# Kernel optimization log

Hardware: AMD Instinct MI355X
Metric: run time of the kernel (lower is better)

## Reference

```python
"""One inference step (prompt group + sample group, shared weights) of a gated-parallel hybrid decoder trunk.

Per layer (DEPTH layers, all weights carry a leading DEPTH axis):
  mod = silu(c) @ w_ada + b_ada -> (shift1, scale1, gate1, shift2, scale2, gate2), each (B, D_MODEL)
  Token-mixing sub-layer on h = RMSNorm(x)*(1+scale1)+shift1:
    z = h @ w_in   (single combined input projection, columns split as
        [conf_value D_CONF | conf_glu_gate D_CONF | rnn_x D_RNN | rnn_gate D_RNN | merge_gate_A D_MODEL | merge_gate_B D_MODEL])
    A: Conformer conv module: GLU -> causal depthwise conv (width 31) -> LayerNorm over channels -> swish -> w_conf_out
    B: Hawk RG-LRU: causal depthwise conv (width 4) -> block-diagonal gates r_t, i_t ->
       h_t = a_t*h_{t-1} + sqrt(1-a_t^2)*(i_t*x_t), a_t = sigmoid(L)^(8 r_t) -> * gelu(rnn_gate) -> w_rnn_out
    merged = sigmoid(merge_gate_A)*A + sigmoid(merge_gate_B)*B ; x += gate1 * (merged @ w_out)
  Channel-mixing sub-layer on h = RMSNorm(x)*(1+scale2)+shift2:
    u = h @ w_up (B,T,2*D_FF) -> causal depthwise conv (width 3) -> gelu(gate half) * value half -> w_down ; x += gate2 * ffn
Final RMSNorm.

Inputs:
  x_prompt (BATCH, SEQ, D_MODEL), x_sample (DEC_BATCH, DEC_SEQ, D_MODEL)
  state_conf_conv (DEPTH, DEC_BATCH, CONF_K-1, D_CONF)   last GLU-output rows fed to the width-31 conv
  state_rnn_conv  (DEPTH, DEC_BATCH, RNN_K-1, D_RNN)     last rnn_x rows fed to the width-4 conv
  state_rnn_h     (DEPTH, DEC_BATCH, D_RNN)              RG-LRU hidden state
  state_ffn_conv  (DEPTH, DEC_BATCH, FFN_K-1, 2*D_FF)    last up-projected rows fed to the width-3 conv
  c_prompt (BATCH, D_MODEL), c_sample (DEC_BATCH, D_MODEL), then weights.
Output tuple:
  (y_prompt (BATCH, SEQ, D_MODEL), y_sample (DEC_BATCH, DEC_SEQ, D_MODEL),
   new_conf_conv_prompt (DEPTH, BATCH, CONF_K-1, D_CONF), new_rnn_conv_prompt (DEPTH, BATCH, RNN_K-1, D_RNN),
   new_rnn_h_prompt (DEPTH, BATCH, D_RNN), new_ffn_conv_prompt (DEPTH, BATCH, FFN_K-1, 2*D_FF),
   new_conf_conv_sample (DEPTH, DEC_BATCH, CONF_K-1, D_CONF), new_rnn_conv_sample (DEPTH, DEC_BATCH, RNN_K-1, D_RNN),
   new_rnn_h_sample (DEPTH, DEC_BATCH, D_RNN), new_ffn_conv_sample (DEPTH, DEC_BATCH, FFN_K-1, 2*D_FF))
"""
import jax, jax.numpy as jnp
from jax import lax

D_MODEL = 1024
BATCH = 8
SEQ = 2048
DEPTH = 1
DEC_BATCH = 128
DEC_SEQ = 8

D_CONF = D_MODEL
CONF_K = 31
D_RNN = 5 * D_MODEL // 4
RNN_BLOCKS = 8
RNN_BLK = D_RNN // RNN_BLOCKS
RNN_K = 4
LRU_C = 8.0
D_FF = 3 * D_MODEL
FFN_K = 3
N_MOD = 6
EPS = 1e-6
IN_SPLITS = [D_CONF, 2 * D_CONF, 2 * D_CONF + D_RNN, 2 * D_CONF + 2 * D_RNN, 2 * D_CONF + 2 * D_RNN + D_MODEL]
D_IN = 2 * D_CONF + 2 * D_RNN + 2 * D_MODEL


def _rmsnorm(x, g):
    xf = x.astype(jnp.float32)
    y = xf * lax.rsqrt(jnp.mean(xf * xf, axis=-1, keepdims=True) + EPS) * g.astype(jnp.float32)
    return y.astype(x.dtype)


def _layernorm(x, g, b):
    xf = x.astype(jnp.float32)
    mu = jnp.mean(xf, axis=-1, keepdims=True)
    var = jnp.mean(jnp.square(xf - mu), axis=-1, keepdims=True)
    y = (xf - mu) * lax.rsqrt(var + EPS) * g.astype(jnp.float32) + b.astype(jnp.float32)
    return y.astype(x.dtype)


def _causal_dwconv(buf, u, w, b):
    """buf (B,K-1,C) past inputs, u (B,T,C), w (K,C), b (C,) -> (out (B,T,C), new buf (B,K-1,C))."""
    k = w.shape[0]
    t = u.shape[1]
    full = jnp.concatenate([buf.astype(u.dtype), u], axis=1)
    out = full[:, 0:t] * w[0]
    for j in range(1, k):
        out = out + full[:, j:j + t] * w[j]
    return out + b, full[:, t:]


def _linear_scan(a, bx, h0):
    """h_t = a_t * h_{t-1} + bx_t over positions. a, bx (B,T,C) f32; h0 (B,C) f32."""
    def step(h, ab):
        a_t, b_t = ab
        h = a_t * h + b_t
        return h, h
    h_last, hs = lax.scan(step, h0, (jnp.swapaxes(a, 0, 1), jnp.swapaxes(bx, 0, 1)))
    return jnp.swapaxes(hs, 0, 1), h_last


def _layer(x, c, conf_buf, rconv_buf, h0, ffn_buf, p):
    bsz, t, _ = x.shape
    mod = jax.nn.silu(c) @ p["w_ada"] + p["b_ada"]
    shift1, scale1, gate1, shift2, scale2, gate2 = [m[:, None, :] for m in jnp.split(mod, N_MOD, axis=-1)]

    h = _rmsnorm(x, p["g_norm1"]) * (1 + scale1) + shift1
    z = h @ p["w_in"]
    conf_v, conf_g, rnn_x, rnn_gate, mg_a, mg_b = jnp.split(z, IN_SPLITS, axis=-1)

    u = conf_v * jax.nn.sigmoid(conf_g)
    u, new_conf_buf = _causal_dwconv(conf_buf, u, p["w_conf_dw"], p["b_conf_dw"])
    u = jax.nn.silu(_layernorm(u, p["g_conf_ln"], p["b_conf_ln"]))
    y_a = u @ p["w_conf_out"]

    xr, new_rconv_buf = _causal_dwconv(rconv_buf, rnn_x, p["w_rnn_conv"], p["b_rnn_conv"])
    xb = xr.reshape(bsz, t, RNN_BLOCKS, RNN_BLK)
    r = jax.nn.sigmoid((jnp.einsum("btgi,gij->btgj", xb, p["w_rg"]).reshape(bsz, t, D_RNN) + p["b_rg"]).astype(jnp.float32))
    ig = jax.nn.sigmoid((jnp.einsum("btgi,gij->btgj", xb, p["w_ig"]).reshape(bsz, t, D_RNN) + p["b_ig"]).astype(jnp.float32))
    log_a = -LRU_C * r * jax.nn.softplus(-p["lru_lambda"].astype(jnp.float32))
    a = jnp.exp(log_a)
    mult = jnp.sqrt(-jnp.expm1(2.0 * log_a))
    bx = mult * ig * xr.astype(jnp.float32)
    hs, h_last = _linear_scan(a, bx, h0.astype(jnp.float32))
    y_b = (hs.astype(x.dtype) * jax.nn.gelu(rnn_gate)) @ p["w_rnn_out"]

    merged = jax.nn.sigmoid(mg_a) * y_a + jax.nn.sigmoid(mg_b) * y_b
    x = x + gate1 * (merged @ p["w_out"])

    h = _rmsnorm(x, p["g_norm2"]) * (1 + scale2) + shift2
    up = h @ p["w_up"]
    up, new_ffn_buf = _causal_dwconv(ffn_buf, up, p["w_ffn_dw"], p["b_ffn_dw"])
    g, v = jnp.split(up, 2, axis=-1)
    x = x + gate2 * ((jax.nn.gelu(g) * v) @ p["w_down"])
    return x, new_conf_buf, new_rconv_buf, h_last.astype(x.dtype), new_ffn_buf


def setup_inputs(seed: int = 0) -> dict:
    key = jax.random.key(seed)
    ks = jax.random.split(key, 40)
    f32 = jnp.float32
    nrm = lambda k, shape, scale: jax.random.normal(k, shape, f32) * scale
    L = DEPTH
    u_a = jax.random.uniform(ks[0], (L, D_RNN), f32, 0.9, 0.999)
    s = u_a ** (1.0 / LRU_C)
    lru_lambda = jnp.log(s / (1.0 - s))
    return {
        "x_prompt": nrm(ks[1], (BATCH, SEQ, D_MODEL), 1.0),
        "x_sample": nrm(ks[2], (DEC_BATCH, DEC_SEQ, D_MODEL), 1.0),
        "state_conf_conv": nrm(ks[3], (L, DEC_BATCH, CONF_K - 1, D_CONF), 0.5),
        "state_rnn_conv": nrm(ks[4], (L, DEC_BATCH, RNN_K - 1, D_RNN), 0.5),
        "state_rnn_h": nrm(ks[5], (L, DEC_BATCH, D_RNN), 0.5),
        "state_ffn_conv": nrm(ks[6], (L, DEC_BATCH, FFN_K - 1, 2 * D_FF), 0.5),
        "c_prompt": nrm(ks[7], (BATCH, D_MODEL), 1.0),
        "c_sample": nrm(ks[8], (DEC_BATCH, D_MODEL), 1.0),
        "w_ada": nrm(ks[9], (L, D_MODEL, N_MOD * D_MODEL), 0.5 * D_MODEL ** -0.5),
        "b_ada": nrm(ks[10], (L, N_MOD * D_MODEL), 0.02),
        "g_norm1": 1.0 + nrm(ks[11], (L, D_MODEL), 0.02),
        "w_in": nrm(ks[12], (L, D_MODEL, D_IN), D_MODEL ** -0.5),
        "w_conf_dw": nrm(ks[13], (L, CONF_K, D_CONF), CONF_K ** -0.5),
        "b_conf_dw": nrm(ks[14], (L, D_CONF), 0.02),
        "g_conf_ln": 1.0 + nrm(ks[15], (L, D_CONF), 0.02),
        "b_conf_ln": nrm(ks[16], (L, D_CONF), 0.02),
        "w_conf_out": nrm(ks[17], (L, D_CONF, D_MODEL), D_CONF ** -0.5),
        "w_rnn_conv": nrm(ks[18], (L, RNN_K, D_RNN), RNN_K ** -0.5),
        "b_rnn_conv": nrm(ks[19], (L, D_RNN), 0.02),
        "w_rg": nrm(ks[20], (L, RNN_BLOCKS, RNN_BLK, RNN_BLK), RNN_BLK ** -0.5),
        "b_rg": nrm(ks[21], (L, D_RNN), 0.02),
        "w_ig": nrm(ks[22], (L, RNN_BLOCKS, RNN_BLK, RNN_BLK), RNN_BLK ** -0.5),
        "b_ig": nrm(ks[23], (L, D_RNN), 0.02),
        "lru_lambda": lru_lambda,
        "w_rnn_out": nrm(ks[24], (L, D_RNN, D_MODEL), D_RNN ** -0.5),
        "w_out": nrm(ks[25], (L, D_MODEL, D_MODEL), D_MODEL ** -0.5),
        "g_norm2": 1.0 + nrm(ks[26], (L, D_MODEL), 0.02),
        "w_up": nrm(ks[27], (L, D_MODEL, 2 * D_FF), D_MODEL ** -0.5),
        "w_ffn_dw": nrm(ks[28], (L, FFN_K, 2 * D_FF), FFN_K ** -0.5),
        "b_ffn_dw": nrm(ks[29], (L, 2 * D_FF), 0.02),
        "w_down": nrm(ks[30], (L, D_FF, D_MODEL), D_FF ** -0.5),
        "g_final": 1.0 + nrm(ks[31], (D_MODEL,), 0.02),
    }


def reference(x_prompt, x_sample, state_conf_conv, state_rnn_conv, state_rnn_h, state_ffn_conv,
              c_prompt, c_sample, w_ada, b_ada, g_norm1, w_in, w_conf_dw, b_conf_dw, g_conf_ln,
              b_conf_ln, w_conf_out, w_rnn_conv, b_rnn_conv, w_rg, b_rg, w_ig, b_ig, lru_lambda,
              w_rnn_out, w_out, g_norm2, w_up, w_ffn_dw, b_ffn_dw, w_down, g_final):
    bp = x_prompt.shape[0]
    dt = x_prompt.dtype
    xp, xs = x_prompt, x_sample
    conf_p, rconv_p, h_p, ffn_p = [], [], [], []
    conf_s, rconv_s, h_s, ffn_s = [], [], [], []
    for l in range(DEPTH):
        p = {"w_ada": w_ada[l], "b_ada": b_ada[l], "g_norm1": g_norm1[l], "w_in": w_in[l],
             "w_conf_dw": w_conf_dw[l], "b_conf_dw": b_conf_dw[l], "g_conf_ln": g_conf_ln[l],
             "b_conf_ln": b_conf_ln[l], "w_conf_out": w_conf_out[l], "w_rnn_conv": w_rnn_conv[l],
             "b_rnn_conv": b_rnn_conv[l], "w_rg": w_rg[l], "b_rg": b_rg[l], "w_ig": w_ig[l],
             "b_ig": b_ig[l], "lru_lambda": lru_lambda[l], "w_rnn_out": w_rnn_out[l],
             "w_out": w_out[l], "g_norm2": g_norm2[l], "w_up": w_up[l], "w_ffn_dw": w_ffn_dw[l],
             "b_ffn_dw": b_ffn_dw[l], "w_down": w_down[l]}
        xp, cb, rb, hl, fb = _layer(
            xp, c_prompt,
            jnp.zeros((bp, CONF_K - 1, D_CONF), dt), jnp.zeros((bp, RNN_K - 1, D_RNN), dt),
            jnp.zeros((bp, D_RNN), dt), jnp.zeros((bp, FFN_K - 1, 2 * D_FF), dt), p)
        conf_p.append(cb); rconv_p.append(rb); h_p.append(hl); ffn_p.append(fb)
        xs, cb, rb, hl, fb = _layer(
            xs, c_sample, state_conf_conv[l], state_rnn_conv[l], state_rnn_h[l], state_ffn_conv[l], p)
        conf_s.append(cb); rconv_s.append(rb); h_s.append(hl); ffn_s.append(fb)
    y_prompt = _rmsnorm(xp, g_final)
    y_sample = _rmsnorm(xs, g_final)
    return (y_prompt, y_sample,
            jnp.stack(conf_p), jnp.stack(rconv_p), jnp.stack(h_p), jnp.stack(ffn_p),
            jnp.stack(conf_s), jnp.stack(rconv_s), jnp.stack(h_s), jnp.stack(ffn_s))
```

## Files before the change

kernel.hip:

```cpp
#include <hip/hip_runtime.h>
#include <hip/hip_cooperative_groups.h>
#include <cstdio>
namespace cg = cooperative_groups;

#define LAS __attribute__((address_space(3)))
typedef unsigned short bf16_t;
typedef short bf16x8 __attribute__((ext_vector_type(8)));
typedef float f32x4 __attribute__((ext_vector_type(4)));
typedef float f32x2 __attribute__((ext_vector_type(2)));
typedef unsigned u32x4 __attribute__((ext_vector_type(4)));
typedef unsigned u32x2 __attribute__((ext_vector_type(2)));

constexpr int MP = 16384, MS = 1024, MT = MP + MS;
constexpr int DM = 1024, DC = 1024, DR = 1280, DFF = 3072, DIN = 6656, NMOD = 6144, NBATCH = 136;
constexpr int SEQ = 2048, DSEQ = 8;
constexpr float EPS = 1e-6f;
constexpr int NTHREADS = 512, NWAVES = 8;
#ifndef REP_PHASE
#define REP_PHASE -1
#endif
#define REPS(k) ((REP_PHASE == (k)) ? 2 : 1)

constexpr size_t A1K = (size_t)MT * 1024 * 2, A1280 = (size_t)MT * 1280 * 2;
constexpr size_t WS_WIN = 0;
// ... 380 lines not shown
#pragma unroll
            for (int ai = 0; ai < 2; ++ai)
#pragma unroll
                for (int bj = 0; bj < 2; ++bj)
#pragma unroll
                    for (int n = 0; n < 2; ++n)
                        *(LAS f32x4*)(exch + (size_t)(((((2 * ai + wr) * 2 + (fr - 14)) * 2 + bj) * 128 + cl + 4 * n) * 4)) = acc[ai][bj][3][n];
        }
        if (wr == 0 && fr < 2) {
#pragma unroll
            for (int bj = 0; bj < 2; ++bj)
#pragma unroll
                for (int n = 0; n < 2; ++n) *(f32x4*)(upa + ((size_t)(u.pm * 2 + fr)) * 6144 + bj * 3072 + u.pn * 128 + cl + 4 * n) = acc[0][bj][0][n];
        }
        if (wr == 1 && fr >= 14) {
#pragma unroll
            for (int bj = 0; bj < 2; ++bj)
#pragma unroll
                for (int n = 0; n < 2; ++n) {
                    *(f32x4*)(upb + ((size_t)(u.pm * 2 + fr - 14)) * 6144 + bj * 3072 + u.pn * 128 + cl + 4 * n) = acc[1][bj][3][n];
                    if ((u.pm & 7) == 7) *(f32x4*)(out + O_FFN_P + ((size_t)((u.pm >> 3) * 2 + fr - 14)) * 6144 + bj * 3072 + u.pn * 128 + cl + 4 * n) = acc[1][bj][3][n];
                }
        }
        *cwd = cwv;
        asm volatile("s_waitcnt lgkmcnt(0)" ::: "memory");
        __builtin_amdgcn_s_barrier(); __builtin_amdgcn_s_barrier();
        asm volatile("" ::: "memory");
        conv_prompt(acc, u, wr, wc, fr, fq);
    }
};

__device__ __forceinline__ void transpose_item(const float* W, int K, int N, bf16_t* WT, int k0, int n0, int nd0, LAS float* scr, int lane) {
#pragma unroll 8
    for (int i = 0; i < 32; ++i) { const int kk = 2 * i + (lane >> 5); scr[kk * 33 + (lane & 31)] = W[(size_t)(k0 + kk) * N + n0 + (lane & 31)]; }
    LDS_FENCE();
    const int c = lane & 7;
#pragma unroll
    for (int j = 0; j < 4; ++j) { const int n = (lane >> 3) + 8 * j; const LAS float* s = scr + (8 * c) * 33 + n;
        u32x4 o; o.x = pk_bf16(s[0 * 33], s[1 * 33]); o.y = pk_bf16(s[2 * 33], s[3 * 33]); o.z = pk_bf16(s[4 * 33], s[5 * 33]); o.w = pk_bf16(s[6 * 33], s[7 * 33]);
        *(u32x4*)(WT + (size_t)(nd0 + n) * K + k0 + 8 * c) = o; }
    LDS_FENCE();
}
__device__ __forceinline__ int perm_in(int n) { if (n >= 2048) return n; const int bj = n >> 10, rem = n & 1023; return 256 * (rem >> 7) + 128 * bj + (rem & 127); }
__device__ __forceinline__ int perm_up(int n) { const int bj = n >= 3072 ? 1 : 0, rem = n - bj * 3072; return 256 * (rem >> 7) + 128 * bj + (rem & 127); }

__device__ __forceinline__ void split8(const float (&v)[8], bf16x8& hi, bf16x8& lo) {
    unsigned h[4], l[4];
#pragma unroll
    for (int i = 0; i < 4; ++i) { h[i] = pk_bf16(v[2 * i], v[2 * i + 1]); l[i] = pk_bf16(v[2 * i] - bf_lo(h[i]), v[2 * i + 1] - bf_hi(h[i])); }
    u32x4 H = {h[0], h[1], h[2], h[3]}, L = {l[0], l[1], l[2], l[3]};
    hi = __builtin_bit_cast(bf16x8, H); lo = __builtin_bit_cast(bf16x8, L);
}

constexpr int TI0 = (1024 / 64) * (DIN / 32), TI1 = TI0 + (1024 / 64) * (1024 / 32), TI2 = TI1 + (1280 / 64) * (1024 / 32), TI3 = TI2 + (1024 / 64) * (1024 / 32),
              TI4 = TI3 + (1024 / 64) * (6144 / 32), TI5 = TI4 + (3072 / 64) * (1024 / 32);
__device__ __forceinline__ void weight_transposes(const Params& P, LAS unsigned char* lds, int lo, int hi, int rot) {
    const int tid = opaque_tid(), lane = tid & 63, wave = tid >> 6;
    unsigned char* ws = P.ws;
    LAS float* scr = (LAS float*)(lds + wave * 8448);
    const int G = gridDim.x, gw = ((blockIdx.x + rot) % G) * NWAVES + wave, NGW = G * NWAVES;
    for (int it = lo + gw; it < hi; it += NGW) {
        const float* W; int K, N, loc, pm; bf16_t* WT;
        if (it < TI0) { W = P.in[11]; K = 1024; N = DIN; WT = (bf16_t*)(ws + WS_WIN); loc = it; pm = 1; }
        else if (it < TI1) { W = P.in[16]; K = 1024; N = 1024; WT = (bf16_t*)(ws + WS_WCA); loc = it - TI0; pm = 0; }
        else if (it < TI2) { W = P.in[24]; K = 1280; N = 1024; WT = (bf16_t*)(ws + WS_WRB); loc = it - TI1; pm = 0; }
        else if (it < TI3) { W = P.in[25]; K = 1024; N = 1024; WT = (bf16_t*)(ws + WS_WO); loc = it - TI2; pm = 0; }
        else if (it < TI4) { W = P.in[27]; K = 1024; N = 6144; WT = (bf16_t*)(ws + WS_WUP); loc = it - TI3; pm = 2; }
        else { W = P.in[30]; K = 3072; N = 1024; WT = (bf16_t*)(ws + WS_WDN); loc = it - TI4; pm = 0; }
        const int nblk = N / 32, kb = loc / nblk, nb = loc % nblk, n0 = nb * 32;
        const int nd0 = pm == 1 ? perm_in(n0) : (pm == 2 ? perm_up(n0) : n0);
        transpose_item(W, K, N, WT, kb * 64, n0, nd0, scr, lane);
    }
}

__device__ __forceinline__ void phase0(const Params& P, LAS unsigned char* lds) {
    const int tid = opaque_tid(), lane = tid & 63, wave = tid >> 6, G = gridDim.x, bid = blockIdx.x;
    unsigned char* ws = P.ws;
    weight_transposes(P, lds, 0, TI0, 0);
    {
        const int gt = bid * NTHREADS + tid, NT = G * NTHREADS;
        bf16_t* wrg = (bf16_t*)(ws + WS_WRG); bf16_t* wig = (bf16_t*)(ws + WS_WIG);
        for (int e = gt; e < 8 * 160 * 160; e += NT) { const int g = e / 25600, rem = e % 25600, j = rem / 160, i = rem % 160;
            const size_t src = (size_t)g * 25600 + (size_t)i * 160 + j;
            wrg[e] = (bf16_t)(pk_bf16(P.in[19][src], 0.f) & 0xffffu); wig[e] = (bf16_t)(pk_bf16(P.in[21][src], 0.f) & 0xffffu); }
        for (int e = gt; e < 1280; e += NT) ((float*)(ws + WS_SP8))[e] = 8.0f * log1pf(expf(-P.in[23][e]));
        for (int e = gt; e < 144 * 128; e += NT) { const int row = e >> 7, k8 = (e & 127) * 8;
            float av[8];
#pragma unroll
            for (int i = 0; i < 8; ++i) av[i] = 0.f;
            if (row < NBATCH) { const float* cp = (row < 8) ? P.in[6] + (size_t)row * 1024 : P.in[7] + (size_t)(row - 8) * 1024;
                const f32x4 c0 = *(const f32x4*)(cp + k8), c1 = *(const f32x4*)(cp + k8 + 4);
#pragma unroll
                for (int i = 0; i < 4; ++i) { av[i] = siluf_(c0[i]); av[4 + i] = siluf_(c1[i]); } }
            bf16x8 hi, lo; split8(av, hi, lo);
            *(bf16x8*)((bf16_t*)(ws + WS_SCH) + (size_t)row * 1024 + k8) = hi; *(bf16x8*)((bf16_t*)(ws + WS_SCL) + (size_t)row * 1024 + k8) = lo; }
        const f32x4* st = (const f32x4*)P.in[2]; f32x4* dst = (f32x4*)(P.out + O_CONF_S);
        for (int e = gt; e < 128 * 22 * 256; e += NT) { const int b = e / (22 * 256), rem = e % (22 * 256), i = rem / 256, c4 = rem % 256;
            dst[((size_t)b * 30 + i) * 256 + c4] = st[((size_t)b * 30 + i + 8) * 256 + c4]; }
    }
}
__device__ __forceinline__ void phase0_mod(const Params& P, LAS unsigned char* lds) {
    const int tid = opaque_tid(), lane = tid & 63, wave = tid >> 6, G = gridDim.x, bid = blockIdx.x;
    unsigned char* ws = P.ws;
    {
        const int fr = lane & 15, fq = lane >> 4;
        LAS float* red = (LAS float*)lds;
        const float* wada = P.in[8]; const float* bada = P.in[9];
        const bf16_t* sch = (const bf16_t*)(ws + WS_SCH); const bf16_t* scl = (const bf16_t*)(ws + WS_SCL);
        float* mod = (float*)(ws + WS_MOD);
        for (int task = bid; task < NMOD / 32; task += G) {
            const int n0 = task * 32, kbase = wave * 128;
            f32x4 acc[2][9];
#pragma unroll
            for (int t = 0; t < 2; ++t)
#pragma unroll
                for (int i = 0; i < 9; ++i) acc[t][i] = (f32x4){0.f, 0.f, 0.f, 0.f};
#pragma unroll 1
            for (int ks = 0; ks < 4; ++ks) {
                const int k0 = kbase + ks * 32 + fq * 8;
                float bv0[8], bv1[8];
#pragma unroll
                for (int i = 0; i < 8; ++i) { bv0[i] = wada[(size_t)(k0 + i) * NMOD + n0 + fr]; bv1[i] = wada[(size_t)(k0 + i) * NMOD + n0 + 16 + fr]; }
                bf16x8 ah[9], al[9];
#pragma unroll
                for (int rt = 0; rt < 9; ++rt) { ah[rt] = *(const bf16x8*)(sch + (size_t)(rt * 16 + fr) * 1024 + k0); al[rt] = *(const bf16x8*)(scl + (size_t)(rt * 16 + fr) * 1024 + k0); }
                bf16x8 bh0, bl0, bh1, bl1; split8(bv0, bh0, bl0); split8(bv1, bh1, bl1);
#pragma unroll
                for (int rt = 0; rt < 9; ++rt) {
                    acc[0][rt] = __builtin_amdgcn_mfma_f32_16x16x32_bf16(ah[rt], bh0, acc[0][rt], 0, 0, 0);
                    acc[0][rt] = __builtin_amdgcn_mfma_f32_16x16x32_bf16(al[rt], bh0, acc[0][rt], 0, 0, 0);
                    acc[0][rt] = __builtin_amdgcn_mfma_f32_16x16x32_bf16(ah[rt], bl0, acc[0][rt], 0, 0, 0);
                    acc[1][rt] = __builtin_amdgcn_mfma_f32_16x16x32_bf16(ah[rt], bh1, acc[1][rt], 0, 0, 0);
                    acc[1][rt] = __builtin_amdgcn_mfma_f32_16x16x32_bf16(al[rt], bh1, acc[1][rt], 0, 0, 0);
                    acc[1][rt] = __builtin_amdgcn_mfma_f32_16x16x32_bf16(ah[rt], bl1, acc[1][rt], 0, 0, 0);
                }
            }
#pragma unroll
            for (int t = 0; t < 2; ++t) {
#pragma unroll
                for (int rt = 0; rt < 9; ++rt)
#pragma unroll
                    for (int j = 0; j < 4; ++j) red[(wave * 144 + rt * 16 + fq * 4 + j) * 16 + fr] = acc[t][rt][j];
                __syncthreads();
                for (int idx = tid; idx < NBATCH * 16; idx += NTHREADS) { const int row = idx >> 4, col = idx & 15;
                    float s = bada[n0 + t * 16 + col];
#pragma unroll
                    for (int w = 0; w < 8; ++w) s += red[(w * 144 + row) * 16 + col];
                    mod[(size_t)row * NMOD + n0 + t * 16 + col] = s; }
                __syncthreads();
            }
        }
    }
    weight_transposes(P, lds, TI0, TI5, 64);
}

template <int MODE>
__device__ __forceinline__ void phase_norm(const float* xp, const float* xs, const bf16_t* xb, const float* g, const float* mod, int shift_off, int scale_off, bf16_t* dst, float* ydst) {
    const int tid = opaque_tid(), lane = tid & 63, wave = tid >> 6;
    const int gw = blockIdx.x * NWAVES + wave, NGW = gridDim.x * NWAVES;
    for (int row0 = gw; row0 < MT; row0 += 2 * NGW) {
        f32x4 v[2][4], gv[4], sc[2][4], sh[2][4];
        int rows[2]; rows[0] = row0; rows[1] = (row0 + NGW < MT) ? row0 + NGW : row0;
#pragma unroll
        for (int j = 0; j < 4; ++j) gv[j] = *(const f32x4*)(g + 4 * lane + 256 * j);
#pragma unroll
        for (int t = 0; t < 2; ++t) {
            const int row = rows[t];
            if (MODE == 0) { const float* xr = (row < MP) ? xp + (size_t)row * 1024 : xs + (size_t)(row - MP) * 1024;
#pragma unroll
                for (int j = 0; j < 4; ++j) v[t][j] = *(const f32x4*)(xr + 4 * lane + 256 * j); }
            else {
#pragma unroll
                for (int j = 0; j < 4; ++j) { const u32x2 w = *(const u32x2*)(xb + (size_t)row * 1024 + 4 * lane + 256 * j); v[t][j] = (f32x4){bf_lo(w.x), bf_hi(w.x), bf_lo(w.y), bf_hi(w.y)}; } }
            if (MODE != 2) { const float* mp = mod + (size_t)batch_of_row(row) * NMOD;
#pragma unroll
                for (int j = 0; j < 4; ++j) { sc[t][j] = *(const f32x4*)(mp + scale_off + 4 * lane + 256 * j); sh[t][j] = *(const f32x4*)(mp + shift_off + 4 * lane + 256 * j); } }
        }
#pragma unroll
        for (int t = 0; t < 2; ++t) {
            const int row = rows[t];
            float ss = 0.f;
#pragma unroll
            for (int j = 0; j < 4; ++j) ss += v[t][j][0] * v[t][j][0] + v[t][j][1] * v[t][j][1] + v[t][j][2] * v[t][j][2] + v[t][j][3] * v[t][j][3];
            const float rstd = rsqrtf(wave_sum(ss) * (1.0f / 1024.0f) + EPS);
#pragma unroll
            for (int j = 0; j < 4; ++j) {
                const int c = 4 * lane + 256 * j;
                if (MODE == 2) { *(f32x4*)(ydst + (size_t)row * 1024 + c) = v[t][j] * rstd * gv[j]; }
                else {
                    f32x4 o;
#pragma unroll
                    for (int i = 0; i < 4; ++i) o[i] = v[t][j][i] * rstd * gv[j][i] * (1.0f + sc[t][j][i]) + sh[t][j][i];
                    u32x2 w; w.x = pk_bf16(o[0], o[1]); w.y = pk_bf16(o[2], o[3]);
                    *(u32x2*)(dst + (size_t)row * 1024 + c) = w;
                }
            }
        }
    }
}

constexpr int RB_RAW = 0, RB_XRB = 21504, RB_SA = 43008, RB_SB = 84992, RB_CAR = 126976;
__device__ __forceinline__ float neg_expm1(float x) {
    const float p = -x * (1.0f + x * (0.5f + x * (0.16666667f + x * (0.041666668f + x * (0.008333334f + x * 0.0013888889f)))));
    return (x > -0.25f) ? p : 1.0f - __expf(x);
}
struct RgPre { u32x4 v[3]; float cst; };
// ... 118 lines not shown
            const int lr0 = sg == 0 ? 0 : (sg == 1 ? 22 : 43), lr1 = sg == 0 ? 22 : (sg == 1 ? 43 : 64);
            float h = 0.f, pr = 1.f;
            float av[22], bv[22];
#pragma unroll
            for (int i = 0; i < 22; ++i) { const int lr = (lr0 + i < lr1) ? lr0 + i : lr1 - 1; av[i] = SA[lr * 164 + ch]; bv[i] = SB[lr * 164 + ch]; }
#pragma unroll
            for (int i = 0; i < 22; ++i) { if (lr0 + i < lr1) { h = av[i] * h + bv[i]; pr *= av[i]; } bv[i] = h; av[i] = pr; }
#pragma unroll
            for (int i = 0; i < 22; ++i) { if (lr0 + i < lr1) { SB[(lr0 + i) * 164 + ch] = bv[i]; SA[(lr0 + i) * 164 + ch] = av[i]; } }
            CAR[sg * 160 + ch] = h; CAR[480 + sg * 160 + ch] = pr;
        } else {
            const int s0 = sg * 3, s1 = (s0 + 3 < 8) ? s0 + 3 : 8;
            for (int s = s0; s < s1; ++s) {
                float h = P.in[4][(size_t)(sb0 + s) * 1280 + chg];
#pragma unroll
                for (int t = 0; t < 8; ++t) { const int lr = s * 8 + t; h = SA[lr * 164 + ch] * h + SB[lr * 164 + ch]; SB[lr * 164 + ch] = h; }
                P.out[O_H_S + (size_t)(sb0 + s) * 1280 + chg] = h;
            }
        }
    }
    __syncthreads();
    if (!sample && tid < 160) {
        const float h0 = CAR[tid], h1 = CAR[160 + tid], h2 = CAR[320 + tid], p0 = CAR[480 + tid], p1 = CAR[640 + tid], p2 = CAR[800 + tid];
        const float c1 = h0, c2 = h1 + p1 * c1;
        ((float*)(ws + WS_HL))[((size_t)b * 32 + c) * 1280 + g * 160 + tid] = h2 + p2 * c2;
        ((float*)(ws + WS_PL))[((size_t)b * 32 + c) * 1280 + g * 160 + tid] = p0 * p1 * p2;
    }
#pragma unroll
    for (int u = 0; u < 3; ++u) { const int idx = u * NTHREADS + tid; if (idx >= 64 * 20) break; const int lr = idx / 20, ch = (idx % 20) * 8;
        const size_t off = (size_t)(r0 + lr) * 1280 + g * 160 + ch;
        const u32x4 gw = gpre[u];
        const float gv[8] = {bf_lo(gw.x), bf_hi(gw.x), bf_lo(gw.y), bf_hi(gw.y), bf_lo(gw.z), bf_hi(gw.z), bf_lo(gw.w), bf_hi(gw.w)};
        f32x4 h0 = *(const LAS f32x4*)(SB + lr * 164 + ch), h1 = *(const LAS f32x4*)(SB + lr * 164 + ch + 4);
        if (!sample) {
            f32x4 p0 = *(const LAS f32x4*)(SA + lr * 164 + ch), p1 = *(const LAS f32x4*)(SA + lr * 164 + ch + 4);
            if (lr >= 22) {
                const int sg = lr >= 43 ? 2 : 1;
#pragma unroll
                for (int k = 0; k < 2; ++k) {
                    const f32x4 e0 = *(const LAS f32x4*)(CAR + ch + 4 * k), q0 = *(const LAS f32x4*)(CAR + 480 + ch + 4 * k);
                    f32x4 cin = e0, qin = q0;
                    if (sg == 2) { const f32x4 e1 = *(const LAS f32x4*)(CAR + 160 + ch + 4 * k), q1 = *(const LAS f32x4*)(CAR + 640 + ch + 4 * k); cin = e1 + q1 * e0; qin = q0 * q1; }
                    if (k == 0) { h0 = h0 + p0 * cin; p0 = p0 * qin; } else { h1 = h1 + p1 * cin; p1 = p1 * qin; }
                }
            }
            u32x4 o2; o2.x = pk_bf16(p0[0] * gv[0], p0[1] * gv[1]); o2.y = pk_bf16(p0[2] * gv[2], p0[3] * gv[3]); o2.z = pk_bf16(p1[0] * gv[4], p1[1] * gv[5]); o2.w = pk_bf16(p1[2] * gv[6], p1[3] * gv[7]);
            *(u32x4*)(pg + off) = o2;
        }
        u32x4 o; o.x = pk_bf16(h0[0] * gv[0], h0[1] * gv[1]); o.y = pk_bf16(h0[2] * gv[2], h0[3] * gv[3]); o.z = pk_bf16(h1[0] * gv[4], h1[1] * gv[5]); o.w = pk_bf16(h1[2] * gv[6], h1[3] * gv[7]);
        *(u32x4*)(gghg + off) = o; }
    __syncthreads();
}

template <int R>
__device__ __forceinline__ void conf_task(const Params& P, LAS unsigned char* lds, int r0, int t0, int sb, bool sample, const f32x2 (&w)[31], f32x2 bias) {
    const int tid = opaque_tid(), lane = tid & 63, wave = tid >> 6;
    const bf16_t* uglu = (const bf16_t*)(P.ws + WS_S1);
    bf16_t* ua = (bf16_t*)(P.ws + WS_S0);
    LAS bf16_t* ST = (LAS bf16_t*)lds;
    {
        constexpr int NCH = (R + 30) * 128, PER = (NCH + NTHREADS - 1) / NTHREADS, NB = PER / 2;
#pragma unroll
        for (int h = 0; h < 2; ++h) {
            u32x4 v[NB]; f32x4 fa[NB], fb[NB];
#pragma unroll
            for (int u = 0; u < NB; ++u) {
                const int idx = (h * NB + u) * NTHREADS + tid, i = idx >> 7, ck = idx & 127;
                v[u] = (u32x4){0u, 0u, 0u, 0u}; fa[u] = (f32x4){0.f, 0.f, 0.f, 0.f}; fb[u] = fa[u];
                if (idx < NCH) {
                    if (!sample) { if (t0 - 30 + i >= 0) v[u] = *(const u32x4*)(uglu + (size_t)(r0 - 30 + i) * 1024 + ck * 8); }
                    else if (i < 30) { const float* sp = P.in[2] + ((size_t)sb * 30 + i) * 1024 + ck * 8; fa[u] = *(const f32x4*)sp; fb[u] = *(const f32x4*)(sp + 4); }
                    else v[u] = *(const u32x4*)(uglu + (size_t)(r0 + i - 30) * 1024 + ck * 8);
                }
            }
#pragma unroll
            for (int u = 0; u < NB; ++u) {
                const int idx = (h * NB + u) * NTHREADS + tid, i = idx >> 7, ck = idx & 127;
                if (idx < NCH) {
                    u32x4 o = v[u];
                    if (sample && i < 30) { o.x = pk_bf16(fa[u][0], fa[u][1]); o.y = pk_bf16(fa[u][2], fa[u][3]); o.z = pk_bf16(fb[u][0], fb[u][1]); o.w = pk_bf16(fb[u][2], fb[u][3]); }
                    *(LAS u32x4*)(ST + i * 1024 + ck * 8) = o;
                }
            }
        }
    }
    __syncthreads();
    f32x2 acc[R];
#pragma unroll
    for (int r = 0; r < R; ++r) acc[r] = bias;
#pragma unroll
    for (int i = 0; i < R + 30; ++i) {
        const unsigned rw = *(const LAS unsigned*)(ST + i * 1024 + 2 * tid);
        const f32x2 v = {bf_lo(rw), bf_hi(rw)};
#pragma unroll
        for (int r = 0; r < R; ++r) { const int tap = i - r; if (tap >= 0 && tap <= 30) acc[r] += v * w[tap]; }
    }
    __syncthreads();
    LAS float* CO = (LAS float*)lds;
#pragma unroll
    for (int r = 0; r < R; ++r) *(LAS f32x2*)(CO + r * 1024 + 2 * tid) = acc[r];
    __syncthreads();
    for (int r = wave; r < R; r += NWAVES) {
        f32x4 v[4]; float s = 0.f;
#pragma unroll
        for (int k = 0; k < 4; ++k) { v[k] = *(const LAS f32x4*)(CO + r * 1024 + 4 * lane + 256 * k); s += (v[k][0] + v[k][1]) + (v[k][2] + v[k][3]); }
        const float mean = wave_sum(s) * (1.0f / 1024.0f); float s2 = 0.f;
#pragma unroll
        for (int k = 0; k < 4; ++k) { v[k] = v[k] - mean; s2 += (v[k][0] * v[k][0] + v[k][1] * v[k][1]) + (v[k][2] * v[k][2] + v[k][3] * v[k][3]); }
        const float rstd = rsqrtf(wave_sum(s2) * (1.0f / 1024.0f) + EPS);
#pragma unroll
        for (int k = 0; k < 4; ++k) { const int c = 4 * lane + 256 * k;
            const f32x4 gv = *(const f32x4*)(P.in[14] + c), bv = *(const f32x4*)(P.in[15] + c);
            float o[4];
#pragma unroll
            for (int i = 0; i < 4; ++i) o[i] = siluf_(v[k][i] * rstd * gv[i] + bv[i]);
            u32x2 wv; wv.x = pk_bf16(o[0], o[1]); wv.y = pk_bf16(o[2], o[3]);
            *(u32x2*)(ua + (size_t)(r0 + r) * 1024 + c) = wv; }
    }
    __syncthreads();
}

__device__ __forceinline__ void fix_task(const Params& P, LAS unsigned char* lds, int q) {
    const int tid = opaque_tid();
    const int b = q / 31, c = 1 + q % 31;
    LAS float* Hs = (LAS float*)lds;
    const float* hl = (const float*)(P.ws + WS_HL) + (size_t)b * 32 * 1280; const float* pl = (const float*)(P.ws + WS_PL) + (size_t)b * 32 * 1280;
    for (int ch = tid; ch < 1280; ch += NTHREADS) {
        float hv[32], pv[32];
#pragma unroll
        for (int cc = 0; cc < 32; ++cc) { const int ce = cc <= c ? cc : c; hv[cc] = hl[(size_t)ce * 1280 + ch]; pv[cc] = pl[(size_t)ce * 1280 + ch]; }
        float H = 0.f;
#pragma unroll
        for (int cc = 0; cc < 31; ++cc) H = (cc < c) ? hv[cc] + pv[cc] * H : H;
        Hs[ch] = H;
        if (c == 31) P.out[O_H_P + (size_t)b * 1280 + ch] = hv[31] + pv[31] * H;
    }
    __syncthreads();
    bf16_t* hg = (bf16_t*)(P.ws + WS_S3); const bf16_t* pg = (const bf16_t*)(P.ws + WS_S4);
    const int r0 = b * 2048 + c * 64;
// ... 93 lines not shown
        if (nloc == 0u) { xcd_barrier_complete(bar, b.x, nloc, nx); b.st[0] = nloc; b.st[1] = nx; }
        const unsigned old = xb_add(&bar[XB_XSUB(b.x)], 1u);
        const unsigned gen = old / nloc;
        if (old + 1u == (gen + 1u) * nloc) {
            __builtin_amdgcn_fence(__ATOMIC_RELEASE, "agent");
            asm volatile("s_waitcnt vmcnt(0)" ::: "memory");
            const unsigned og = xb_add(&bar[XB_TOP], 1u);
            const unsigned tg = og / nx;
            if (og + 1u == (tg + 1u) * nx) xb_add(&bar[XB_TOPGEN], 1u);
            else XB_SPIN(xb_ld(&bar[XB_TOPGEN]) == tg, bar);
            __builtin_amdgcn_fence(__ATOMIC_ACQUIRE, "agent");
            xb_add(&bar[XB_XGEN(b.x)], 1u);
            asm volatile("s_waitcnt vmcnt(0)" ::: "memory");
        } else {
            XB_SPIN(xb_ld(&bar[XB_XGEN(b.x)]) == gen, bar);
            __builtin_amdgcn_fence(__ATOMIC_ACQUIRE, "agent");
            asm volatile("s_waitcnt vmcnt(0)" ::: "memory");
        }
    }
    __syncthreads();
}

__global__ void __launch_bounds__(NTHREADS, 2) fwd_megakernel(Params P) {
    extern __shared__ __attribute__((aligned(16))) unsigned char lds_raw[];
    LAS unsigned char* lds = (LAS unsigned char*)lds_raw;
    cg::grid_group grid = cg::this_grid();
    const int tid = threadIdx.x, G = gridDim.x, bid = blockIdx.x;
    unsigned char* ws = P.ws;
    float* mod = (float*)(ws + WS_MOD);
    bf16_t* xmid = (bf16_t*)(ws + WS_S3);
    if (tid < 4) ((LAS unsigned*)(lds + LDS_BARW))[tid] = 0u;
    __syncthreads();
    const XcdBarrier xbar = xcd_barrier_post((unsigned*)(ws + WS_BAR), (volatile LAS unsigned*)(lds + LDS_BARW));
    if (P.ws == nullptr) grid.sync();

    for (int rep = 0; rep < REPS(0); ++rep) { phase0(P, lds); xcd_barrier(xbar); phase0_mod(P, lds); xcd_barrier(xbar); }
    phase_norm<0>(P.in[0], P.in[1], nullptr, P.in[10], mod, 0, 1024, (bf16_t*)(ws + WS_S0), nullptr);
    xcd_barrier(xbar);
    for (int rep = 0; rep < REPS(2); ++rep) {
        if (rep) xcd_barrier(xbar);
        pg8::Gemm g{(const bf16_t*)(ws + WS_S0), (const bf16_t*)(ws + WS_WIN), MT, DIN, 1024}; pg8::StaticOrder S; S.init(MT, DIN, G, bid);
        EpiIn E{(bf16_t*)(ws + WS_S1), (bf16_t*)(ws + WS_S2), (bf16_t*)(ws + WS_S3), (bf16_t*)(P.out + O_Y), (bf16_t*)(P.out + O_Y) + (size_t)MT * 1024, P.out};
        pg8::gemm_phase<EpiIn>(lds, g, S, E);
    }
    xcd_barrier(xbar);
    {
        const int vb = (G % 8 == 0) ? (bid % 8) * (G / 8) + bid / 8 : bid;
        { RgPre pre; if (vb < 2176) rglru_prefetch(P, vb, opaque_tid(), pre);
          for (int q = vb; q < 2176; q += G) rglru_task(P, lds, q, pre, (q + G < 2176) ? q + G : -1); }
        f32x2 w[31];
#pragma unroll
        for (int j = 0; j < 31; ++j) w[j] = *(const f32x2*)(P.in[12] + (size_t)j * 1024 + 2 * tid);
        const f32x2 bias = *(const f32x2*)(P.in[13] + 2 * tid);
        for (int rep = 0; rep < REPS(3); ++rep)
        for (int q = (vb + G / 2) % G; q < 1152; q += G) {
            if (q < 1024) { const int b = q >> 7, t0 = (q & 127) * 16; conf_task<16>(P, lds, b * 2048 + t0, t0, 0, false, w, bias); }
            else { const int sb = q - 1024; conf_task<8>(P, lds, MP + sb * 8, 0, sb, true, w, bias); }
        }
    }
    xcd_barrier(xbar);
    for (int q = bid; q < 248; q += G) fix_task(P, lds, q);
    xcd_barrier(xbar);
    for (int rep = 0; rep < REPS(5); ++rep) {
        if (rep) xcd_barrier(xbar);
        pg8::StaticOrder S; S.init(MP, 1024, G, bid);
        { pg8::Gemm g{(const bf16_t*)(ws + WS_S0), (const bf16_t*)(ws + WS_WCA), MP, 1024, 1024};
          EpiMerge<0> E{(bf16_t*)(ws + WS_S1), (const bf16_t*)(P.out + O_Y)}; pg8::gemm_phase<EpiMerge<0>>(lds, g, S, E); }
        { pg8::Gemm g{(const bf16_t*)(ws + WS_S3), (const bf16_t*)(ws + WS_WRB), MP, 1024, 1280};
          EpiMerge<1> E{(bf16_t*)(ws + WS_S1), (const bf16_t*)(P.out + O_Y) + (size_t)MT * 1024}; pg8::gemm_phase<EpiMerge<1>>(lds, g, S, E); }
        {
            const int t2 = opaque_tid(), lane = t2 & 63, wave = t2 >> 6, fr = lane & 15, fq = lane >> 4;
            const bf16_t* sga = (const bf16_t*)(P.out + O_Y); const bf16_t* sgb = sga + (size_t)MT * 1024; bf16_t* mg = (bf16_t*)(ws + WS_S1);
            for (int t = bid; t < 256; t += G) {
                const int m0 = MP + (t >> 5) * 128, n0 = (t & 31) * 32;
                f32x4 a1[2] = {{0.f, 0.f, 0.f, 0.f}, {0.f, 0.f, 0.f, 0.f}}, a2[2] = {{0.f, 0.f, 0.f, 0.f}, {0.f, 0.f, 0.f, 0.f}};
                small_gemm<1024>(lds, (const bf16_t*)(ws + WS_S0), (const bf16_t*)(ws + WS_WCA), m0, n0, t2, a1);
                small_gemm<1280>(lds, (const bf16_t*)(ws + WS_S3), (const bf16_t*)(ws + WS_WRB), m0, n0, t2, a2);
#pragma unroll
                for (int ct = 0; ct < 2; ++ct) { const size_t off = (size_t)(m0 + wave * 16 + fr) * 1024 + n0 + ct * 16 + 4 * fq;
                    const u32x2 ga = *(const u32x2*)(sga + off), gb = *(const u32x2*)(sgb + off);
                    u32x2 o; o.x = pk_bf16(a1[ct][0] * bf_lo(ga.x) + a2[ct][0] * bf_lo(gb.x), a1[ct][1] * bf_hi(ga.x) + a2[ct][1] * bf_hi(gb.x));
                    o.y = pk_bf16(a1[ct][2] * bf_lo(ga.y) + a2[ct][2] * bf_lo(gb.y), a1[ct][3] * bf_hi(ga.y) + a2[ct][3] * bf_hi(gb.y));
                    *(u32x2*)(mg + off) = o; }
            }
        }
    }
    xcd_barrier(xbar);
    for (int rep = 0; rep < REPS(6); ++rep) {
        if (rep) xcd_barrier(xbar);
        pg8::Gemm g{(const bf16_t*)(ws + WS_S1), (const bf16_t*)(ws + WS_WO), MP, 1024, 1024}; pg8::StaticOrder S; S.init(MP, 1024, G, bid);
        EpiRes<false> E{P.in[0], xmid, mod, 2048}; pg8::gemm_phase<EpiRes<false>>(lds, g, S, E);
        {
            const int t2 = opaque_tid(), lane = t2 & 63, wave = t2 >> 6, fr = lane & 15, fq = lane >> 4;
            for (int t = bid; t < 256; t += G) {
                const int m0 = MP + (t >> 5) * 128, n0 = (t & 31) * 32;
                f32x4 a1[2] = {{0.f, 0.f, 0.f, 0.f}, {0.f, 0.f, 0.f, 0.f}};
                small_gemm<1024>(lds, (const bf16_t*)(ws + WS_S1), (const bf16_t*)(ws + WS_WO), m0, n0, t2, a1);
                const int r = m0 + wave * 16 + fr;
#pragma unroll
                for (int ct = 0; ct < 2; ++ct) { const int c = n0 + ct * 16 + 4 * fq;
                    const f32x4 xv = *(const f32x4*)(P.in[1] + (size_t)(r - MP) * 1024 + c), gv = *(const f32x4*)(mod + (size_t)batch_of_row(r) * NMOD + 2048 + c);
                    const f32x4 o = xv + gv * a1[ct]; u32x2 w; w.x = pk_bf16(o[0], o[1]); w.y = pk_bf16(o[2], o[3]);
                    *(u32x2*)(xmid + (size_t)r * 1024 + c) = w; }
            }
        }
    }
    xcd_barrier(xbar);
    phase_norm<1>(nullptr, nullptr, xmid, P.in[26], mod, 3072, 4096, (bf16_t*)(ws + WS_S0), nullptr);
    xcd_barrier(xbar);
    for (int rep = 0; rep < REPS(8); ++rep) {
// ... 85 lines not shown
```

Measured before the change: 1.131 ms.

## Prefetch next conformer conv tile into registers and move all weight transposes before mod GEMM

Adds a register prefetch of the next prompt conv task's 46 input rows, issued right after the current tile is staged in LDS, so global-load latency overlaps the depthwise conv compute. It also merges the two weight-transpose passes into a single loop that runs at the start of phase0, instead of placing the bulk of them after the adaptive-modulation GEMM. The prefetch costs 48 extra VGPRs per thread, which may reduce occupancy or cause spills. Moving the transposes lengthens the work before the first barrier, which may change how that phase balances.

```diff
diff --git a/kernel.hip b/kernel.hip
--- a/kernel.hip
+++ b/kernel.hip
@@ -456,31 +456,27 @@
     hi = __builtin_bit_cast(bf16x8, H); lo = __builtin_bit_cast(bf16x8, L);
 }
 
-constexpr int TI0 = (1024 / 64) * (DIN / 32), TI1 = TI0 + (1024 / 64) * (1024 / 32), TI2 = TI1 + (1280 / 64) * (1024 / 32), TI3 = TI2 + (1024 / 64) * (1024 / 32),
-              TI4 = TI3 + (1024 / 64) * (6144 / 32), TI5 = TI4 + (3072 / 64) * (1024 / 32);
-__device__ __forceinline__ void weight_transposes(const Params& P, LAS unsigned char* lds, int lo, int hi, int rot) {
-    const int tid = opaque_tid(), lane = tid & 63, wave = tid >> 6;
-    unsigned char* ws = P.ws;
-    LAS float* scr = (LAS float*)(lds + wave * 8448);
-    const int G = gridDim.x, gw = ((blockIdx.x + rot) % G) * NWAVES + wave, NGW = G * NWAVES;
-    for (int it = lo + gw; it < hi; it += NGW) {
-        const float* W; int K, N, loc, pm; bf16_t* WT;
-        if (it < TI0) { W = P.in[11]; K = 1024; N = DIN; WT = (bf16_t*)(ws + WS_WIN); loc = it; pm = 1; }
-        else if (it < TI1) { W = P.in[16]; K = 1024; N = 1024; WT = (bf16_t*)(ws + WS_WCA); loc = it - TI0; pm = 0; }
-        else if (it < TI2) { W = P.in[24]; K = 1280; N = 1024; WT = (bf16_t*)(ws + WS_WRB); loc = it - TI1; pm = 0; }
-        else if (it < TI3) { W = P.in[25]; K = 1024; N = 1024; WT = (bf16_t*)(ws + WS_WO); loc = it - TI2; pm = 0; }
-        else if (it < TI4) { W = P.in[27]; K = 1024; N = 6144; WT = (bf16_t*)(ws + WS_WUP); loc = it - TI3; pm = 2; }
-        else { W = P.in[30]; K = 3072; N = 1024; WT = (bf16_t*)(ws + WS_WDN); loc = it - TI4; pm = 0; }
-        const int nblk = N / 32, kb = loc / nblk, nb = loc % nblk, n0 = nb * 32;
-        const int nd0 = pm == 1 ? perm_in(n0) : (pm == 2 ? perm_up(n0) : n0);
-        transpose_item(W, K, N, WT, kb * 64, n0, nd0, scr, lane);
-    }
-}
-
 __device__ __forceinline__ void phase0(const Params& P, LAS unsigned char* lds) {
     const int tid = opaque_tid(), lane = tid & 63, wave = tid >> 6, G = gridDim.x, bid = blockIdx.x;
     unsigned char* ws = P.ws;
-    weight_transposes(P, lds, 0, TI0, 0);
+    {
+        LAS float* scr = (LAS float*)(lds + wave * 8448);
+        const int gw = bid * NWAVES + wave, NGW = G * NWAVES;
+        constexpr int I0 = (1024 / 64) * (DIN / 32), I1 = I0 + (1024 / 64) * (1024 / 32), I2 = I1 + (1280 / 64) * (1024 / 32), I3 = I2 + (1024 / 64) * (1024 / 32),
+                      I4 = I3 + (1024 / 64) * (6144 / 32), I5 = I4 + (3072 / 64) * (1024 / 32);
+        for (int it = gw; it < I5; it += NGW) {
+            const float* W; int K, N, loc, pm; bf16_t* WT;
+            if (it < I0) { W = P.in[11]; K = 1024; N = DIN; WT = (bf16_t*)(ws + WS_WIN); loc = it; pm = 1; }
+            else if (it < I1) { W = P.in[16]; K = 1024; N = 1024; WT = (bf16_t*)(ws + WS_WCA); loc = it - I0; pm = 0; }
+            else if (it < I2) { W = P.in[24]; K = 1280; N = 1024; WT = (bf16_t*)(ws + WS_WRB); loc = it - I1; pm = 0; }
+            else if (it < I3) { W = P.in[25]; K = 1024; N = 1024; WT = (bf16_t*)(ws + WS_WO); loc = it - I2; pm = 0; }
+            else if (it < I4) { W = P.in[27]; K = 1024; N = 6144; WT = (bf16_t*)(ws + WS_WUP); loc = it - I3; pm = 2; }
+            else { W = P.in[30]; K = 3072; N = 1024; WT = (bf16_t*)(ws + WS_WDN); loc = it - I4; pm = 0; }
+            const int nblk = N / 32, kb = loc / nblk, nb = loc % nblk, n0 = nb * 32;
+            const int nd0 = pm == 1 ? perm_in(n0) : (pm == 2 ? perm_up(n0) : n0);
+            transpose_item(W, K, N, WT, kb * 64, n0, nd0, scr, lane);
+        }
+    }
     {
         const int gt = bid * NTHREADS + tid, NT = G * NTHREADS;
         bf16_t* wrg = (bf16_t*)(ws + WS_WRG); bf16_t* wig = (bf16_t*)(ws + WS_WIG);
@@ -555,7 +551,6 @@
             }
         }
     }
-    weight_transposes(P, lds, TI0, TI5, 64);
 }
 
 template <int MODE>
@@ -780,12 +775,25 @@
     __syncthreads();
 }
 
-template <int R>
-__device__ __forceinline__ void conf_task(const Params& P, LAS unsigned char* lds, int r0, int t0, int sb, bool sample, const f32x2 (&w)[31], f32x2 bias) {
+struct CfPre { u32x4 v[12]; };
+__device__ __forceinline__ void conf_prefetch(const Params& P, int r0, int t0, int tid, CfPre& pre) {
+    const bf16_t* uglu = (const bf16_t*)(P.ws + WS_S1);
+#pragma unroll
+    for (int u = 0; u < 12; ++u) { const int idx = u * NTHREADS + tid, i = idx >> 7, ck = idx & 127;
+        pre.v[u] = (u32x4){0u, 0u, 0u, 0u};
+        if (idx < 46 * 128 && t0 - 30 + i >= 0) pre.v[u] = *(const u32x4*)(uglu + (size_t)(r0 - 30 + i) * 1024 + ck * 8); }
+}
+template <int R, bool USEPRE>
+__device__ __forceinline__ void conf_task(const Params& P, LAS unsigned char* lds, int r0, int t0, int sb, bool sample, const f32x2 (&w)[31], f32x2 bias, CfPre& pre, int nr0, int nt0) {
     const int tid = opaque_tid(), lane = tid & 63, wave = tid >> 6;
     const bf16_t* uglu = (const bf16_t*)(P.ws + WS_S1);
     bf16_t* ua = (bf16_t*)(P.ws + WS_S0);
     LAS bf16_t* ST = (LAS bf16_t*)lds;
+    if (USEPRE) {
+#pragma unroll
+        for (int u = 0; u < 12; ++u) { const int idx = u * NTHREADS + tid, i = idx >> 7, ck = idx & 127;
+            if (idx < 46 * 128) *(LAS u32x4*)(ST + i * 1024 + ck * 8) = pre.v[u]; }
+    } else
     {
         constexpr int NCH = (R + 30) * 128, PER = (NCH + NTHREADS - 1) / NTHREADS, NB = PER / 2;
 #pragma unroll
@@ -813,6 +821,7 @@
         }
     }
     __syncthreads();
+    if (USEPRE && nr0 >= 0) conf_prefetch(P, nr0, nt0, tid, pre);
     f32x2 acc[R];
 #pragma unroll
     for (int r = 0; r < R; ++r) acc[r] = bias;
@@ -1012,10 +1021,15 @@
 #pragma unroll
         for (int j = 0; j < 31; ++j) w[j] = *(const f32x2*)(P.in[12] + (size_t)j * 1024 + 2 * tid);
         const f32x2 bias = *(const f32x2*)(P.in[13] + 2 * tid);
-        for (int rep = 0; rep < REPS(3); ++rep)
+        CfPre cpre;
+        for (int rep = 0; rep < REPS(3); ++rep) {
+        { const int q0 = (vb + G / 2) % G; conf_prefetch(P, (q0 >> 7) * 2048 + (q0 & 127) * 16, (q0 & 127) * 16, tid, cpre); }
         for (int q = (vb + G / 2) % G; q < 1152; q += G) {
-            if (q < 1024) { const int b = q >> 7, t0 = (q & 127) * 16; conf_task<16>(P, lds, b * 2048 + t0, t0, 0, false, w, bias); }
-            else { const int sb = q - 1024; conf_task<8>(P, lds, MP + sb * 8, 0, sb, true, w, bias); }
+            if (q < 1024) { const int b = q >> 7, t0 = (q & 127) * 16; const int qn = q + G;
+                const int nr0 = (qn < 1024) ? (qn >> 7) * 2048 + (qn & 127) * 16 : -1, nt0 = (qn & 127) * 16;
+                conf_task<16, true>(P, lds, b * 2048 + t0, t0, 0, false, w, bias, cpre, nr0, nt0); }
+            else { const int sb = q - 1024; conf_task<8, false>(P, lds, MP + sb * 8, 0, sb, true, w, bias, cpre, -1, 0); }
+        }
         }
     }
     xcd_barrier(xbar);
```

Result: no change. 1.127 ms (-0.3%).
